# Optimization experiments

Measured on AMD Instinct MI355X. Metric: run time of the kernel, lower is better.

The kernel has to match this reference:

```python
"""Interleaved hybrid decoder trunk: 4 pre-RMSNorm residual layers.
Even layers use a causal Conformer convolution module, odd layers use a causal
multi-scale pooling mixer (PoolFormer style). Every layer then cross-attends
(4 heads) into 256 fixed memory tokens and applies a dense squared-ReLU MLP.
A final RMSNorm closes the trunk.

Inputs : x   (BATCH, SEQ, D_MODEL) float32
         mem (BATCH, MEM_LEN, D_MODEL) float32, plus learned parameters.
Output : (BATCH, SEQ, D_MODEL)
"""
import math
import jax, jax.numpy as jnp
from jax import lax

D_MODEL = 1024
BATCH = 8
SEQ = 2048
DEPTH = 4

MEM_LEN = 256
N_MIXERS = 2
N_CONV_LAYERS = (DEPTH + 1) // 2
N_POOL_LAYERS = DEPTH // 2
N_XHEADS = 4
XHEAD_DIM = D_MODEL // N_XHEADS
D_FF = 4 * D_MODEL
CONV_WIDTH = 31
POOL_WINDOWS = (2, 4, 8, 16)
N_POOL_GROUPS = len(POOL_WINDOWS)
POOL_GROUP_DIM = D_MODEL // N_POOL_GROUPS
RMS_EPS = 1e-6
LN_EPS = 1e-5


def rmsnorm(x, g):
    xf = x.astype(jnp.float32)
    y = xf * lax.rsqrt(jnp.mean(xf * xf, axis=-1, keepdims=True) + RMS_EPS)
    return (y * g.astype(jnp.float32)).astype(x.dtype)


def layernorm(x, g, b):
    xf = x.astype(jnp.float32)
    mu = jnp.mean(xf, axis=-1, keepdims=True)
    var = jnp.mean(jnp.square(xf - mu), axis=-1, keepdims=True)
    y = (xf - mu) * lax.rsqrt(var + LN_EPS)
    return (y * g.astype(jnp.float32) + b.astype(jnp.float32)).astype(x.dtype)


def conv_mixer(h, w_in, b_in, w_dw, b_dw, ln_g, ln_b, w_out, b_out):
    u = h @ w_in + b_in
    a, gate = jnp.split(u, 2, axis=-1)
    u = a * jax.nn.sigmoid(gate)
    u = lax.conv_general_dilated(
        u, w_dw[:, None, :].astype(u.dtype),
        window_strides=(1,), padding=[(CONV_WIDTH - 1, 0)],
        dimension_numbers=("NWC", "WIO", "NWC"),
        feature_group_count=D_MODEL) + b_dw
    u = jax.nn.silu(layernorm(u, ln_g, ln_b))
    return u @ w_out + b_out


def pool_mixer(h, w_pool, scale):
    B, S, D = h.shape
    hf = h.astype(jnp.float32)
    cs = jnp.cumsum(hf, axis=1)
    count = jnp.arange(1, S + 1, dtype=jnp.float32)
    groups = []
    for g, w in enumerate(POOL_WINDOWS):
        sl = slice(g * POOL_GROUP_DIM, (g + 1) * POOL_GROUP_DIM)
        c = cs[..., sl]
        lagged = jnp.pad(c, ((0, 0), (w, 0), (0, 0)))[:, :S]
        mean = (c - lagged) / jnp.minimum(count, float(w))[None, :, None]
        groups.append(mean - hf[..., sl])
    p = jnp.stack(groups, axis=2).astype(h.dtype)
    y = jnp.einsum("bsgc,gcd->bsgd", p, w_pool).reshape(B, S, D)
    return y * scale


def mem_cross_attn(h, memn, wq, wk, wv, wo):
    B, S, D = h.shape
    q = (h @ wq).reshape(B, S, N_XHEADS, XHEAD_DIM)
    k = (memn @ wk).reshape(B, MEM_LEN, N_XHEADS, XHEAD_DIM)
    v = (memn @ wv).reshape(B, MEM_LEN, N_XHEADS, XHEAD_DIM)
    s = jnp.einsum("bshd,bmhd->bhsm", q, k).astype(jnp.float32) * (1.0 / math.sqrt(XHEAD_DIM))
    p = jax.nn.softmax(s, axis=-1).astype(v.dtype)
    o = jnp.einsum("bhsm,bmhd->bshd", p, v).reshape(B, S, D)
    return o @ wo


def sqrelu_mlp(h, w1, w2):
    return jnp.square(jax.nn.relu(h @ w1)) @ w2


def setup_inputs(seed: int = 0) -> dict:
    key = jax.random.key(seed)
    ks = jax.random.split(key, 24)
    D = D_MODEL
    nrm = lambda k, shape, fan_in: jax.random.normal(k, shape, jnp.float32) * (fan_in ** -0.5)
    gain = lambda k, shape: 1.0 + 0.05 * jax.random.normal(k, shape, jnp.float32)
    small = lambda k, shape: 0.02 * jax.random.normal(k, shape, jnp.float32)
    return {
        "x": jax.random.normal(ks[0], (BATCH, SEQ, D), jnp.float32),
        "mem": jax.random.normal(ks[1], (BATCH, MEM_LEN, D), jnp.float32),
        "mem_norm": gain(ks[2], (D,)),
        "norm_mix": gain(ks[3], (DEPTH, D)),
        "norm_xattn": gain(ks[4], (DEPTH, D)),
        "norm_mlp": gain(ks[5], (DEPTH, D)),
        "conv_w_in": nrm(ks[6], (N_CONV_LAYERS, D, 2 * D), D),
        "conv_b_in": small(ks[7], (N_CONV_LAYERS, 2 * D)),
        "conv_w_dw": nrm(ks[8], (N_CONV_LAYERS, CONV_WIDTH, D), CONV_WIDTH),
        "conv_b_dw": small(ks[9], (N_CONV_LAYERS, D)),
        "conv_ln_g": gain(ks[10], (N_CONV_LAYERS, D)),
        "conv_ln_b": small(ks[11], (N_CONV_LAYERS, D)),
        "conv_w_out": nrm(ks[12], (N_CONV_LAYERS, D, D), D),
        "conv_b_out": small(ks[13], (N_CONV_LAYERS, D)),
        "pool_w": nrm(ks[14], (N_POOL_LAYERS, N_POOL_GROUPS, POOL_GROUP_DIM, POOL_GROUP_DIM), POOL_GROUP_DIM),
        "pool_scale": gain(ks[15], (N_POOL_LAYERS, D)),
        "xattn_wq": nrm(ks[16], (DEPTH, D, D), D),
        "xattn_wk": nrm(ks[17], (DEPTH, D, D), D),
        "xattn_wv": nrm(ks[18], (DEPTH, D, D), D),
        "xattn_wo": nrm(ks[19], (DEPTH, D, D), D),
        "mlp_w1": nrm(ks[20], (DEPTH, D, D_FF), D),
        "mlp_w2": nrm(ks[21], (DEPTH, D_FF, D), D_FF),
        "final_norm": gain(ks[22], (D,)),
    }


def reference(x, mem, mem_norm, norm_mix, norm_xattn, norm_mlp,
              conv_w_in, conv_b_in, conv_w_dw, conv_b_dw, conv_ln_g, conv_ln_b,
              conv_w_out, conv_b_out, pool_w, pool_scale,
              xattn_wq, xattn_wk, xattn_wv, xattn_wo, mlp_w1, mlp_w2, final_norm):
    memn = rmsnorm(mem, mem_norm)
    for i in range(DEPTH):
        j = i // N_MIXERS
        h = rmsnorm(x, norm_mix[i])
        if i % N_MIXERS == 0:
            x = x + conv_mixer(h, conv_w_in[j], conv_b_in[j], conv_w_dw[j], conv_b_dw[j],
                               conv_ln_g[j], conv_ln_b[j], conv_w_out[j], conv_b_out[j])
        else:
            x = x + pool_mixer(h, pool_w[j], pool_scale[j])
        x = x + mem_cross_attn(rmsnorm(x, norm_xattn[i]), memn,
                               xattn_wq[i], xattn_wk[i], xattn_wv[i], xattn_wo[i])
        x = x + sqrelu_mlp(rmsnorm(x, norm_mlp[i]), mlp_w1[i], mlp_w2[i])
    return rmsnorm(x, final_norm)
```

## Files before the change

### kernel.hip

```cpp
#include <hip/hip_runtime.h>
#include <hip/hip_cooperative_groups.h>
#include <cstdio>
#include <cstdint>
namespace cg = cooperative_groups;

#ifndef MK_PER_PHASE
#define MK_PER_PHASE 0
#endif

#ifndef LAST_PH
#define LAST_PH 99
#endif
#define LAS __attribute__((address_space(3)))
typedef unsigned short bf16_t;
typedef short bf16x8 __attribute__((ext_vector_type(8)));
typedef float f32x4 __attribute__((ext_vector_type(4)));
typedef float f32x2 __attribute__((ext_vector_type(2)));
typedef unsigned u32x4 __attribute__((ext_vector_type(4)));
typedef unsigned u32x2 __attribute__((ext_vector_type(2)));

constexpr int D = 1024, NB = 8, SEQ = 2048, M = NB * SEQ, FF = 4096, MEML = 256, MEMR = NB * MEML, CW = 31;
constexpr float RMS_EPS = 1e-6f, LN_EPS = 1e-5f;
constexpr float LOG2E = 1.4426950408889634f;
typedef unsigned long long u64;
// ... 34 lines not shown

struct Unit { int pm, pn; };
struct Gemm { const bf16_t* A; const bf16_t* Bt; int lda, ldb, K; long a_pm, a_pn, b_pn, b_b; };

struct Order {
    int nM, nN, nwg, G, c;
    __device__ __forceinline__ void init(int nM_, int nN_, int G_, int c_) { nM = nM_; nN = nN_; nwg = nM * nN; G = G_; c = c_; }
    __device__ __forceinline__ bool next(int i, Unit& u) const {
        const long L = (long)i * G + c; if (L >= nwg) return false;
        int wgid = (int)L; { const int q = nwg / NXCD, r = nwg % NXCD, xcd = wgid % NXCD, off = wgid / NXCD; wgid = (xcd < r ? xcd * (q + 1) : r * (q + 1) + (xcd - r) * q) + off; }
        const int nig = WGM * nN, gid = wgid / nig, fm = gid * WGM, gsz = (nM - fm) < WGM ? (nM - fm) : WGM;
        u.pm = fm + ((wgid % nig) % gsz); u.pn = (wgid % nig) / gsz; return true;
    }
};


struct EpiBf {
    bf16_t* O; int ldc; const u64* ssq; float cs; int act;
    __device__ __forceinline__ void operator()(f32x4 (&acc)[2][2][4][2], const Unit& u, int wid, int lane_) const {
        int lane = lane_; asm volatile("" : "+v"(lane));
        const int wr = wid >> 2, wc = wid & 3, fr = lane & 15, fq = lane >> 4;
        const int row0 = u.pm * BM + wr * 64 + fr, col0 = u.pn * BM + wc * 32 + 8 * fq;
#pragma unroll
        for (int ai = 0; ai < 2; ++ai)
#pragma unroll
            for (int m = 0; m < 4; ++m) {
                const int r = row0 + ai * HALF + m * 16;
                float rs = cs; if (ssq) rs *= rstd_of(ssq[r]);
                bf16_t* rowp = O + (size_t)r * ldc + col0;
#pragma unroll
                for (int bj = 0; bj < 2; ++bj) {
                    f32x4 v0 = acc[ai][bj][m][0] * rs, v1 = acc[ai][bj][m][1] * rs;
                    if (act) {
#pragma unroll
                        for (int j = 0; j < 4; ++j) { const float a = fmaxf(v0[j], 0.f), b = fmaxf(v1[j], 0.f); v0[j] = a * a; v1[j] = b * b; }
                    }
                    u32x4 w; w.x = cvt_pk_bf16(v0[0], v0[1]); w.y = cvt_pk_bf16(v0[2], v0[3]); w.z = cvt_pk_bf16(v1[0], v1[1]); w.w = cvt_pk_bf16(v1[2], v1[3]);
                    *(u32x4*)(rowp + bj * HALF) = w;
                }
            }
    }
};
struct EpiGlu {
    bf16_t* O; const float* bias; const u64* ssq;
    __device__ __forceinline__ void operator()(f32x4 (&acc)[2][2][4][2], const Unit& u, int wid, int lane_) const {
        int lane = lane_; asm volatile("" : "+v"(lane));
        const int wr = wid >> 2, wc = wid & 3, fr = lane & 15, fq = lane >> 4;
        const int row0 = u.pm * BM + wr * 64 + fr, ch0 = u.pn * HALF + wc * 32 + 8 * fq;
        f32x4 ba[2], bg[2];
#pragma unroll
        for (int n = 0; n < 2; ++n) { ba[n] = *(const f32x4*)(bias + ch0 + 4 * n); bg[n] = *(const f32x4*)(bias + D + ch0 + 4 * n); }
#pragma unroll
        for (int ai = 0; ai < 2; ++ai)
#pragma unroll
            for (int m = 0; m < 4; ++m) {
                const int r = row0 + ai * HALF + m * 16;
                const float rs = rstd_of(ssq[r]);
                f32x4 o[2];
#pragma unroll
                for (int n = 0; n < 2; ++n) {
                    const f32x4 a = acc[ai][0][m][n] * rs + ba[n], g = acc[ai][1][m][n] * rs + bg[n];
#pragma unroll
                    for (int j = 0; j < 4; ++j) o[n][j] = a[j] * __builtin_amdgcn_rcpf(1.0f + __builtin_amdgcn_exp2f(-g[j] * LOG2E));
                }
                u32x4 w; w.x = cvt_pk_bf16(o[0][0], o[0][1]); w.y = cvt_pk_bf16(o[0][2], o[0][3]); w.z = cvt_pk_bf16(o[1][0], o[1][1]); w.w = cvt_pk_bf16(o[1][2], o[1][3]);
                *(u32x4*)(O + (size_t)r * D + ch0) = w;
            }
    }
};
struct EpiRes {
    bf16_t* xb; const float* bias; u64* ssq_next;
    __device__ __forceinline__ void operator()(f32x4 (&acc)[2][2][4][2], const Unit& u, int wid, int lane_) const {
        int lane = lane_; asm volatile("" : "+v"(lane));
        const int wr = wid >> 2, wc = wid & 3, fr = lane & 15, fq = lane >> 4;
        const int row0 = u.pm * BM + wr * 64 + fr, col0 = u.pn * BM + wc * 32 + 8 * fq;
        f32x4 bv[2][2];
#pragma unroll
        for (int bj = 0; bj < 2; ++bj)
#pragma unroll
            for (int n = 0; n < 2; ++n) bv[bj][n] = bias ? *(const f32x4*)(bias + col0 + bj * HALF + 4 * n) : (f32x4){0.f, 0.f, 0.f, 0.f};
#pragma unroll
        for (int ai = 0; ai < 2; ++ai)
#pragma unroll
            for (int m = 0; m < 4; ++m) {
                const int r = row0 + ai * HALF + m * 16; const size_t off = (size_t)r * D + col0;
                float ss = 0.f;
#pragma unroll
                for (int bj = 0; bj < 2; ++bj) {
                    const u32x4 xo = *(const u32x4*)(xb + off + bj * HALF);
                    f32x4 x0 = (f32x4){bf_lo(xo.x), bf_hi(xo.x), bf_lo(xo.y), bf_hi(xo.y)}, x1 = (f32x4){bf_lo(xo.z), bf_hi(xo.z), bf_lo(xo.w), bf_hi(xo.w)};
                    x0 += acc[ai][bj][m][0] + bv[bj][0]; x1 += acc[ai][bj][m][1] + bv[bj][1];
                    u32x4 w; w.x = cvt_pk_bf16(x0[0], x0[1]); w.y = cvt_pk_bf16(x0[2], x0[3]); w.z = cvt_pk_bf16(x1[0], x1[1]); w.w = cvt_pk_bf16(x1[2], x1[3]);
                    *(u32x4*)(xb + off + bj * HALF) = w;
                    x0 = (f32x4){bf_lo(w.x), bf_hi(w.x), bf_lo(w.y), bf_hi(w.y)}; x1 = (f32x4){bf_lo(w.z), bf_hi(w.z), bf_lo(w.w), bf_hi(w.w)};
                    ss += (x0[0] * x0[0] + x0[1] * x0[1]) + (x0[2] * x0[2] + x0[3] * x0[3]) + (x1[0] * x1[0] + x1[1] * x1[1]) + (x1[2] * x1[2] + x1[3] * x1[3]);
                }
                ss += shx(ss, lane, 16); ss += shx(ss, lane, 32);
                if (fq == 0) __hip_atomic_fetch_add(ssq_next + r, (u64)(ss * SSQ_SCALE), __ATOMIC_RELAXED, __HIP_MEMORY_SCOPE_AGENT);
            }
    }
};
struct EpiSoftmax {
    bf16_t* P; LAS f32x2* ex;
    __device__ __forceinline__ void operator()(f32x4 (&acc)[2][2][4][2], const Unit& u, int wid, int lane_) const {
        int lane = lane_; asm volatile("" : "+v"(lane));
        const int wr = wid >> 2, wc = wid & 3, fr = lane & 15, fq = lane >> 4;
        const int row0 = u.pm * BM + wr * 64 + fr, col0 = u.pn * BM + wc * 32 + 8 * fq;
        float mxs[2][4];
#pragma unroll
        for (int ai = 0; ai < 2; ++ai)
#pragma unroll
            for (int m = 0; m < 4; ++m) {
                float mx = -3.0e38f;
#pragma unroll
                for (int bj = 0; bj < 2; ++bj)
#pragma unroll
                    for (int n = 0; n < 2; ++n) { const f32x4 v = acc[ai][bj][m][n]; mx = fmaxf(mx, fmaxf(fmaxf(v[0], v[1]), fmaxf(v[2], v[3]))); }
                mx = fmaxf(mx, shx(mx, lane, 16)); mx = fmaxf(mx, shx(mx, lane, 32));
                float l = 0.f;
#pragma unroll
                for (int bj = 0; bj < 2; ++bj)
#pragma unroll
                    for (int n = 0; n < 2; ++n) { f32x4 v = acc[ai][bj][m][n];
#pragma unroll
                        for (int j = 0; j < 4; ++j) { v[j] = __builtin_amdgcn_exp2f((v[j] - mx) * LOG2E); l += v[j]; }
                        acc[ai][bj][m][n] = v; }
                l += shx(l, lane, 16); l += shx(l, lane, 32);
                mxs[ai][m] = mx;
                if (fq == 0) ex[(ai * HALF + wr * 64 + m * 16 + fr) * 4 + wc] = (f32x2){mx, l};
            }
        asm volatile("s_waitcnt lgkmcnt(0)" ::: "memory"); __builtin_amdgcn_s_barrier(); asm volatile("" ::: "memory");
#pragma unroll
        for (int ai = 0; ai < 2; ++ai)
#pragma unroll
            for (int m = 0; m < 4; ++m) {
                const int lr = ai * HALF + wr * 64 + m * 16 + fr;
                const f32x2 a = ex[lr * 4 + 0], b = ex[lr * 4 + 1], c = ex[lr * 4 + 2], d = ex[lr * 4 + 3];
                const float MX = fmaxf(fmaxf(a.x, b.x), fmaxf(c.x, d.x));
                const float L = a.y * __builtin_amdgcn_exp2f((a.x - MX) * LOG2E) + b.y * __builtin_amdgcn_exp2f((b.x - MX) * LOG2E)
                              + c.y * __builtin_amdgcn_exp2f((c.x - MX) * LOG2E) + d.y * __builtin_amdgcn_exp2f((d.x - MX) * LOG2E);
                const float f = __builtin_amdgcn_exp2f((mxs[ai][m] - MX) * LOG2E) / L;
                bf16_t* rowp = P + (size_t)(row0 + ai * HALF + m * 16) * D + col0;
#pragma unroll
                for (int bj = 0; bj < 2; ++bj) {
                    const f32x4 v0 = acc[ai][bj][m][0] * f, v1 = acc[ai][bj][m][1] * f;
                    u32x4 w; w.x = cvt_pk_bf16(v0[0], v0[1]); w.y = cvt_pk_bf16(v0[2], v0[3]); w.z = cvt_pk_bf16(v1[0], v1[1]); w.w = cvt_pk_bf16(v1[2], v1[3]);
                    *(u32x4*)(rowp + bj * HALF) = w;
                }
            }
        asm volatile("s_waitcnt lgkmcnt(0)" ::: "memory"); __builtin_amdgcn_s_barrier(); asm volatile("" ::: "memory");
    }
};

__device__ __forceinline__ void glds_s(const char* sbase, unsigned voff, unsigned lds_dst) {
    asm volatile("s_mov_b32 m0, %2\n\ts_nop 0\n\tglobal_load_lds_dwordx4 %0, %1" :: "v"(voff), "s"(sbase), "s"(lds_dst) : "memory", "m0");
}
template <class Epi, bool ALIGN_EPI>
__device__ __forceinline__ void gemm_phase(LAS unsigned char* lds, const Gemm g, const Order& S, const Epi& E, const int tid) {
    const int wid = __builtin_amdgcn_readfirstlane(tid >> 6), lane = tid & 63, wr = wid >> 2, wc = wid & 3, fr = lane & 15, fq = lane >> 4;
    const int nt = g.K / BK;
    unsigned voffA[2], voffB[2];
#pragma unroll
    for (int i = 0; i < 2; ++i) { int R, C; stage_rc(tid * 16 + i * 8192, R, C); const int Rb = (R & ~31) + perm32(R & 31);
        voffA[i] = (unsigned)(R * g.lda + C) * 2u; voffB[i] = (unsigned)(Rb * g.ldb + C) * 2u; }
    const size_t kstep = (size_t)(BK * 2);
    const size_t hstepA = (size_t)HALF * g.lda * 2, hstepB = (size_t)HALF * g.ldb * 2;
    const unsigned ldsbase = (unsigned)(size_t)lds + (unsigned)wid * 1024u;
    const int aoff = lds_byte(wr * 64 + fr, fq * 8), boff = lds_byte(wc * 32 + fr, fq * 8);
#define PG8_SA(b, h) (((b) * 2 + (h)) * HTB)
#define PG8_SB(b, h) ((4 + (b) * 2 + (h)) * HTB)
#define PG8_STAGE(bufoff, gbase, voff) do { _Pragma("unroll") for (int _i = 0; _i < 2; ++_i) \
        glds_s((const char*)(gbase), (voff)[_i], ldsbase + (unsigned)((bufoff) + _i * 8192)); } while (0)
#define PG8_LDA(dst, b, h) do { _Pragma("unroll") for (int m = 0; m < 4; ++m) _Pragma("unroll") for (int k = 0; k < 2; ++k) dst[m][k] = *(const LAS bf16x8*)(lds + PG8_SA(b, h) + aoff + m * 2048 + k * 1024); } while (0)
#define PG8_LDB(dst, b, h) do { _Pragma("unroll") for (int n = 0; n < 2; ++n) _Pragma("unroll") for (int k = 0; k < 2; ++k) dst[n][k] = *(const LAS bf16x8*)(lds + PG8_SB(b, h) + boff + n * 2048 + k * 1024); } while (0)
#define PG8_MMA(ai, bj, At, Bt) do { __builtin_amdgcn_s_setprio(1); _Pragma("unroll") for (int m = 0; m < 4; ++m) _Pragma("unroll") for (int n = 0; n < 2; ++n) _Pragma("unroll") for (int k = 0; k < 2; ++k) \
        acc[ai][bj][m][n] = __builtin_amdgcn_mfma_f32_16x16x32_bf16(Bt[n][k], At[m][k], acc[ai][bj][m][n], 0, 0, 0); __builtin_amdgcn_s_setprio(0); } while (0)
#define PG8_WAIT_V(n) asm volatile("s_waitcnt vmcnt(" #n ")" ::: "memory")
#define PG8_WAIT_L(n) asm volatile("s_waitcnt lgkmcnt(" #n ")" ::: "memory")
#define PG8_BAR __builtin_amdgcn_s_barrier()
#define PG8_SCHED __builtin_amdgcn_sched_barrier(0)
#define PG8_ABASE(u) ((const char*)(g.A + (size_t)(u).pm * g.a_pm + (size_t)(u).pn * g.a_pn))
#define PG8_BBASE(u) ((const char*)(g.Bt + (size_t)(u).pn * g.b_pn + (size_t)((u).pm >> 3) * g.b_b))
    Unit cur, nxt; int ui = 0;
    if (!S.next(0, cur)) return;
    f32x4 acc[2][2][4][2];
#pragma unroll
    for (int a = 0; a < 2; ++a)
#pragma unroll
        for (int b = 0; b < 2; ++b)
#pragma unroll
            for (int m = 0; m < 4; ++m)
#pragma unroll
                for (int n = 0; n < 2; ++n) acc[a][b][m][n] = (f32x4){0.f, 0.f, 0.f, 0.f};
    bf16x8 At[4][2], B0[2][2], B1[2][2];
    const char* cA = PG8_ABASE(cur); const char* cB = PG8_BBASE(cur);
    PG8_STAGE(PG8_SB(0, 0), cB, voffB); PG8_STAGE(PG8_SB(0, 1), cB + hstepB, voffB); PG8_STAGE(PG8_SA(0, 0), cA, voffA); PG8_STAGE(PG8_SA(0, 1), cA + hstepA, voffA);
    if (wr == 1) PG8_BAR;
    PG8_WAIT_V(2); PG8_BAR;
    PG8_STAGE(PG8_SB(1, 0), cB + kstep, voffB); PG8_STAGE(PG8_SA(1, 0), cA + kstep, voffA); PG8_STAGE(PG8_SB(1, 1), cB + hstepB + kstep, voffB);
    PG8_WAIT_V(6); PG8_BAR;
    for (;;) {
        const bool has_next = S.next(ui + 1, nxt);
        const char* nA = has_next ? PG8_ABASE(nxt) : cA; const char* nB = has_next ? PG8_BBASE(nxt) : cB;
        for (int t = 0; t < nt; t += 2) {
            const bool last = (t == nt - 2);
            const char* a1 = cA + (size_t)(t + 1) * kstep;
            const char* a2 = last ? nA : cA + (size_t)(t + 2) * kstep; const char* b2 = last ? nB : cB + (size_t)(t + 2) * kstep;
            const char* a3 = a2 + kstep; const char* b3 = b2 + kstep;
            PG8_LDB(B0, 0, 0); PG8_LDB(B1, 0, 1); PG8_SCHED; PG8_LDA(At, 0, 0); PG8_STAGE(PG8_SA(1, 1), a1 + hstepA, voffA);
            PG8_WAIT_V(8); PG8_WAIT_L(0); PG8_BAR; PG8_MMA(0, 0, At, B0); PG8_MMA(0, 1, At, B1); PG8_BAR; PG8_SCHED;
            PG8_LDA(At, 0, 1); PG8_STAGE(PG8_SB(0, 0), b2, voffB); PG8_STAGE(PG8_SB(0, 1), b2 + hstepB, voffB); PG8_STAGE(PG8_SA(0, 0), a2, voffA);
            PG8_WAIT_V(8); PG8_WAIT_L(0); PG8_BAR; PG8_MMA(1, 0, At, B0); PG8_MMA(1, 1, At, B1); PG8_BAR; PG8_SCHED;
            PG8_LDB(B0, 1, 0); PG8_LDB(B1, 1, 1); PG8_SCHED; PG8_LDA(At, 1, 0); PG8_STAGE(PG8_SA(0, 1), a2 + hstepA, voffA);
            PG8_WAIT_V(8); PG8_WAIT_L(0); PG8_BAR; PG8_MMA(0, 0, At, B0); PG8_MMA(0, 1, At, B1); PG8_BAR; PG8_SCHED;
            PG8_LDA(At, 1, 1); PG8_STAGE(PG8_SB(1, 0), b3, voffB); PG8_STAGE(PG8_SB(1, 1), b3 + hstepB, voffB); PG8_STAGE(PG8_SA(1, 0), a3, voffA);
            PG8_WAIT_V(8); PG8_WAIT_L(0); PG8_BAR; PG8_MMA(1, 0, At, B0); PG8_MMA(1, 1, At, B1); PG8_BAR; PG8_SCHED;
        }
        if constexpr (ALIGN_EPI) { if (wr == 0) PG8_BAR; }
        E(acc, cur, wid, lane);
        if (!has_next) break;
#pragma unroll
        for (int a = 0; a < 2; ++a)
#pragma unroll
            for (int b = 0; b < 2; ++b)
#pragma unroll
                for (int m = 0; m < 4; ++m)
#pragma unroll
                    for (int n = 0; n < 2; ++n) acc[a][b][m][n] = (f32x4){0.f, 0.f, 0.f, 0.f};
        cur = nxt; cA = nA; cB = nB; ++ui;
        if constexpr (ALIGN_EPI) { if (wr == 1) PG8_BAR; }
    }
    PG8_WAIT_V(0);
    if constexpr (!ALIGN_EPI) { if (wr == 0) PG8_BAR; }
    PG8_BAR;
#undef PG8_SA
#undef PG8_SB
#undef PG8_STAGE
#undef PG8_LDA
#undef PG8_LDB
#undef PG8_MMA
#undef PG8_WAIT_V
#undef PG8_WAIT_L
#undef PG8_BAR
#undef PG8_SCHED
#undef PG8_ABASE
#undef PG8_BBASE
}
}

struct TrItem { const float* W; int ldw, src_n0, k0; bf16_t* WT; int ldt, dst_n0; const float* rs; const float* cs; };
__device__ __forceinline__ void tr_load(const TrItem& d, float (&v)[32], int lane) {
    const float* wp = d.W + (size_t)(d.k0 + (lane >> 5)) * d.ldw + d.src_n0 + (lane & 31);
#pragma unroll
    for (int i = 0; i < 32; ++i) v[i] = wp[(size_t)(2 * i) * d.ldw];
}
__device__ __forceinline__ void tr_finish(const TrItem& d, const float (&v)[32], LAS float* scr, int lane) {
    const float csv = d.cs ? d.cs[d.src_n0 + (lane & 31)] : 1.0f;
#pragma unroll
    for (int i = 0; i < 32; ++i) { const int kk = 2 * i + (lane >> 5); float t = v[i]; if (d.rs) t *= d.rs[d.k0 + kk]; scr[kk * 33 + (lane & 31)] = t * csv; }
    asm volatile("s_waitcnt lgkmcnt(0)" ::: "memory");
    const int c = lane & 7;
#pragma unroll
    for (int j = 0; j < 4; ++j) { const int n = (lane >> 3) + 8 * j; const LAS float* s = scr + (8 * c) * 33 + n;
        u32x4 o; o.x = cvt_pk_bf16(s[0 * 33], s[1 * 33]); o.y = cvt_pk_bf16(s[2 * 33], s[3 * 33]); o.z = cvt_pk_bf16(s[4 * 33], s[5 * 33]); o.w = cvt_pk_bf16(s[6 * 33], s[7 * 33]);
        *(u32x4*)(d.WT + (size_t)(d.dst_n0 + n) * d.ldt + d.k0 + 8 * c) = o; }
    asm volatile("s_waitcnt lgkmcnt(0)" ::: "memory");
}
__device__ __forceinline__ bool conv_mat(int& r, const float* W, int K, int N, bf16_t* WT, const float* rs, const float* cs, bool glu, TrItem& d) {
    const int nblk = N / 32, items = (K / 64) * nblk;
    if (r >= items) { r -= items; return false; }
    const int kb = r / nblk, nb = r % nblk, n0 = nb * 32;
    d.W = W; d.ldw = N; d.src_n0 = glu ? ((n0 >> 8) * 128 + (n0 & 127) + ((n0 >> 7) & 1) * D) : n0; d.k0 = kb * 64; d.WT = WT; d.ldt = K; d.dst_n0 = n0; d.rs = rs; d.cs = cs;
    return true;
}

struct Args { const float* in[23]; float* out; unsigned char* ws; int lo, hi; };
typedef LAS const unsigned long long* PtrTab;
__device__ __forceinline__ const float* inptr(PtrTab tab, int k) {
    const unsigned long long v = tab[k];
    return (const float*)(((unsigned long long)(unsigned)__builtin_amdgcn_readfirstlane((int)(v >> 32)) << 32) | (unsigned long long)(unsigned)__builtin_amdgcn_readfirstlane((int)v));
}
#define INP(k) inptr(tab, (k))

__device__ __forceinline__ void decode_item(PtrTab tab, unsigned char* ws_, int i, int it, TrItem& d) {
    int r = it;
    if (i < 0) { constexpr int I1 = (D / 64) * (D / 32); const int mtx = it / I1, l = mtx & 3; r = it % I1;
        conv_mat(r, (mtx < 4 ? INP(17) : INP(18)) + (size_t)l * D * D, D, D, (bf16_t*)(ws_ + (mtx < 4 ? WS_WKT : WS_WVT)) + (size_t)l * D * D, nullptr, nullptr, false, d); return; }
    unsigned char* lw = ws_ + WS_LW + (size_t)(i & 1) * LW_SET; const int j = i >> 1;
    if (!(i & 1)) {
        if (conv_mat(r, INP(6) + (size_t)j * D * 2 * D, D, 2 * D, (bf16_t*)(lw + LW_WIN), INP(3) + i * D, nullptr, true, d)) return;
        if (conv_mat(r, INP(12) + (size_t)j * D * D, D, D, (bf16_t*)(lw + LW_WOUT), nullptr, nullptr, false, d)) return;
    } else {
        const int g = r >> 5;
        if (g < 4) { r &= 31; conv_mat(r, INP(14) + ((size_t)j * 4 + g) * 65536, 256, 256, (bf16_t*)(lw + LW_WIN) + (size_t)g * 65536, nullptr, INP(15) + j * D + g * 256, false, d); return; }
        r -= 128;
    }
    if (conv_mat(r, INP(16) + (size_t)i * D * D, D, D, (bf16_t*)(lw + LW_WQ), INP(4) + i * D, nullptr, false, d)) return;
    if (conv_mat(r, INP(19) + (size_t)i * D * D, D, D, (bf16_t*)(lw + LW_WO), nullptr, nullptr, false, d)) return;
    if (conv_mat(r, INP(20) + (size_t)i * D * FF, D, FF, (bf16_t*)(lw + LW_W1), INP(5) + i * D, nullptr, false, d)) return;
    conv_mat(r, INP(21) + (size_t)i * FF * D, FF, D, (bf16_t*)(lw + LW_W2), nullptr, nullptr, false, d);
}
__device__ __forceinline__ void convert_job(PtrTab tab, unsigned char* ws_, int i, LAS float* scr, int gw, int NGW, int lane) {
    const int I_MIX = !(i & 1) ? (D / 64) * (2 * D / 32) + (D / 64) * (D / 32) : 4 * (256 / 64) * (256 / 32);
    const int NITEMS = (i < 0) ? 8 * (D / 64) * (D / 32) : I_MIX + 2 * (D / 64) * (D / 32) + 2 * (D / 64) * (FF / 32);
    int it = gw; if (it >= NITEMS) return;
    TrItem d0; float v0[32];
    decode_item(tab, ws_, i, it, d0); tr_load(d0, v0, lane);
    for (;;) {
        const int it2 = it + NGW; const bool has = it2 < NITEMS;
        TrItem d1; float v1[32];
        if (has) { decode_item(tab, ws_, i, it2, d1); tr_load(d1, v1, lane); }
        tr_finish(d0, v0, scr, lane);
        if (!has) break;
        d0 = d1; it = it2;
#pragma unroll
        for (int q = 0; q < 32; ++q) v0[q] = v1[q];
    }
}

__device__ __forceinline__ void dw_phase(const bf16_t* GLU, bf16_t* V, const float* wdw, const float* bdw, const float* lng, const float* lnb, LAS float* red, int bid, int G, int tid) {
    const int lane = tid & 63, wave = tid >> 6;
    f32x2 wk[CW];
#pragma unroll
    for (int k = 0; k < CW; ++k) wk[k] = *(const f32x2*)(wdw + k * D + 2 * tid);
    const f32x2 bd = *(const f32x2*)(bdw + 2 * tid), lg = *(const f32x2*)(lng + 2 * tid), lb = *(const f32x2*)(lnb + 2 * tid);
    const unsigned* G32 = (const unsigned*)GLU; unsigned* V32 = (unsigned*)V;
    LAS f32x2* part = (LAS f32x2*)red;
    LAS f32x2* stat = (LAS f32x2*)(red + 256);
    const int ustart = (G == 256) ? (bid & 7) * 128 + (bid >> 3) * 4 : bid, ustep = (G == 256) ? 1 : G, uend = (G == 256) ? ustart + 4 : M / 16;
    unsigned raw[46];
    if (ustart < uend) { const int t0 = (ustart & 127) * 16; int vb = (ustart * 16 - 30) * 512 + tid; asm volatile("" : "+v"(vb));
#pragma unroll
        for (int r = 0; r < 46; ++r) raw[r] = (t0 - 30 + r >= 0) ? G32[vb + r * 512] : 0u; }
    for (int unit = ustart; unit < uend; unit += ustep) {
        const int t0 = (unit & 127) * 16, rowbase = unit * 16;
        f32x2 win[46];
#pragma unroll
        for (int r = 0; r < 46; ++r) win[r] = (f32x2){bf_lo(raw[r]), bf_hi(raw[r])};
        f32x2 o[16];
#pragma unroll
        for (int t = 0; t < 16; ++t) { f32x2 a = bd;
#pragma unroll
            for (int k = 0; k < CW; ++k) a = __builtin_elementwise_fma(wk[k], win[t + k], a);
            o[t] = a; }
        if (unit + ustep < uend) { const int nu = unit + ustep, nt0 = (nu & 127) * 16; int vb = (nu * 16 - 30) * 512 + tid; asm volatile("" : "+v"(vb));
#pragma unroll
            for (int r = 0; r < 46; ++r) raw[r] = (nt0 - 30 + r >= 0) ? G32[vb + r * 512] : 0u; }
#pragma unroll
        for (int t = 0; t < 16; ++t) {
            const float s1 = wave_sum(o[t].x + o[t].y, lane), s2 = wave_sum(o[t].x * o[t].x + o[t].y * o[t].y, lane);
            if (lane == 0) part[wave * 16 + t] = (f32x2){s1, s2};
        }
        asm volatile("s_waitcnt lgkmcnt(0)" ::: "memory"); __builtin_amdgcn_s_barrier(); asm volatile("" ::: "memory");
        if (tid < 16) { float s1 = 0.f, s2 = 0.f;
#pragma unroll
            for (int w = 0; w < 8; ++w) { const f32x2 p = part[w * 16 + tid]; s1 += p.x; s2 += p.y; }
            const float mean = s1 * (1.0f / D), var = fmaxf(s2 * (1.0f / D) - mean * mean, 0.f);
            stat[tid] = (f32x2){mean, rsqrtf(var + LN_EPS)}; }
        asm volatile("s_waitcnt lgkmcnt(0)" ::: "memory"); __builtin_amdgcn_s_barrier(); asm volatile("" ::: "memory");
#pragma unroll
        for (int t = 0; t < 16; ++t) {
            const f32x2 st = stat[t];
            float y0 = (o[t].x - st.x) * st.y * lg.x + lb.x, y1 = (o[t].y - st.x) * st.y * lg.y + lb.y;
            y0 = y0 * __builtin_amdgcn_rcpf(1.0f + __builtin_amdgcn_exp2f(-y0 * LOG2E)); y1 = y1 * __builtin_amdgcn_rcpf(1.0f + __builtin_amdgcn_exp2f(-y1 * LOG2E));
            V32[(size_t)(rowbase + t) * 512 + tid] = cvt_pk_bf16(y0, y1);
        }
        asm volatile("s_waitcnt lgkmcnt(0)" ::: "memory"); __builtin_amdgcn_s_barrier(); asm volatile("" ::: "memory");
    }
}

template <int W>
__device__ __forceinline__ void pl_unit(const bf16_t* XBs, const u64* ssq, bf16_t* PP, int rowbase, int t0, int tid, f32x2 g) {
    float h0[31], h1[31];
#pragma unroll
    for (int r = 16 - W; r < 31; ++r) {
        const int t = t0 - 15 + r;
        if (t >= 0) { const int row = rowbase - 15 + r; const float rs = rstd_of(ssq[row]);
            const unsigned v = ((const unsigned*)XBs)[(size_t)row * 512 + tid]; h0[r] = bf_lo(v) * rs * g.x; h1[r] = bf_hi(v) * rs * g.y; }
        else { h0[r] = 0.f; h1[r] = 0.f; }
    }
    unsigned* P32 = (unsigned*)PP;
#pragma unroll
    for (int t = 0; t < 16; ++t) {
        float s0 = 0.f, s1 = 0.f;
#pragma unroll
        for (int j = 0; j < W; ++j) { s0 += h0[15 + t - j]; s1 += h1[15 + t - j]; }
        const int cnt = (t0 + t + 1) < W ? (t0 + t + 1) : W; const float inv = 1.0f / (float)cnt;
        P32[(size_t)(rowbase + t) * 512 + tid] = cvt_pk_bf16(s0 * inv - h0[15 + t], s1 * inv - h1[15 + t]);
    }
}
__device__ __forceinline__ void pl_phase(const bf16_t* X, const u64* ssq, const float* gain, bf16_t* PP, int bid, int G, int tid) {
    const f32x2 g = *(const f32x2*)(gain + 2 * tid); const int grp = __builtin_amdgcn_readfirstlane(tid >> 7);
    const int ustart = (G == 256) ? (bid & 7) * 128 + (bid >> 3) * 4 : bid, ustep = (G == 256) ? 1 : G, uend = (G == 256) ? ustart + 4 : M / 16;
    for (int unit = ustart; unit < uend; unit += ustep) {
        const int t0 = (unit & 127) * 16, rowbase = unit * 16;
        if (grp == 0) pl_unit<2>(X, ssq, PP, rowbase, t0, tid, g);
        else if (grp == 1) pl_unit<4>(X, ssq, PP, rowbase, t0, tid, g);
        else if (grp == 2) pl_unit<8>(X, ssq, PP, rowbase, t0, tid, g);
        else pl_unit<16>(X, ssq, PP, rowbase, t0, tid, g);
    }
}

#define XB_TMO      128
#define XB_XCNT(j)  (256  + 64 * (j))
#define XB_XSUB(j)  (1280 + 64 * (j))
#define XB_XGEN(j)  (2304 + 64 * (j))
#define XB_TOP      3328
#define XB_TOPGEN   3392
#define XB_LSUB(j)  (3456 + 64 * (j))
#define XB_LGEN(j)  (4480 + 64 * (j))
#define XB_GMASK(j) (5504 + (j))
#define XCD_BAR_WORDS 5632
#define XB_SPIN_CAP (1u << 18)
__device__ __forceinline__ unsigned xb_ld(unsigned* p)              { return __hip_atomic_load(p, __ATOMIC_RELAXED, __HIP_MEMORY_SCOPE_AGENT); }
__device__ __forceinline__ unsigned xb_add(unsigned* p, unsigned v) { return __hip_atomic_fetch_add(p, v, __ATOMIC_RELAXED, __HIP_MEMORY_SCOPE_AGENT); }
__device__ __forceinline__ unsigned xb_xcc_id() { return (unsigned)__builtin_amdgcn_s_getreg((3 << 11) | 20) & 0xFu; }
#define XB_SPIN(cond, bar) do { unsigned _sp = 0; while (cond) { __builtin_amdgcn_s_sleep(1); \
    if ((++_sp & 255u) == 0u) { if (xb_ld(&(bar)[XB_TMO])) break; if (_sp > XB_SPIN_CAP) { atomicAdd(&(bar)[XB_TMO], 1u); break; } } } } while (0)
struct XcdBarrier { unsigned* bar; unsigned x; volatile LAS unsigned* st; };
__device__ __forceinline__ void xcd_barrier_complete(unsigned* bar, unsigned x, unsigned& nloc, unsigned& nx) {
    const unsigned G = gridDim.x * gridDim.y * gridDim.z;
    unsigned sum, cnt, mine, sp = 0u;
    for (;;) {
        sum = 0u; cnt = 0u; mine = 0u;
#pragma unroll
        for (unsigned j = 0; j < 16; ++j) { const unsigned c = xb_ld(&bar[XB_XCNT(j)]); sum += c; cnt += (c > 0u) ? 1u : 0u; mine = (j == x) ? c : mine; }
        if (sum == G) break;
        __builtin_amdgcn_s_sleep(1);
        if ((++sp & 255u) == 0u) { if (xb_ld(&bar[XB_TMO])) break; if (sp > XB_SPIN_CAP) { atomicAdd(&bar[XB_TMO], 1u); break; } }
    }
    nloc = mine > 0u ? mine : 1u; nx = cnt > 0u ? cnt : 1u;
}
__device__ __forceinline__ void xcd_barrier(unsigned* bar_, volatile LAS unsigned* st_) {
    XcdBarrier b; b.bar = bar_; b.st = st_; b.x = xb_xcc_id();
    asm volatile("s_waitcnt vmcnt(0)" ::: "memory");
    __syncthreads();
    if (threadIdx.x == 0) {
        unsigned* bar = b.bar;
        __builtin_amdgcn_s_waitcnt(0);
        unsigned nloc = b.st[0], nx = b.st[1];
        if (nloc == 0u) { xcd_barrier_complete(bar, b.x, nloc, nx); b.st[0] = nloc; b.st[1] = nx; }
        const unsigned old = xb_add(&bar[XB_XSUB(b.x)], 1u);
        const unsigned gen = old / nloc;
        if (old + 1u == (gen + 1u) * nloc) {
            __builtin_amdgcn_fence(__ATOMIC_RELEASE, "agent");
            asm volatile("s_waitcnt vmcnt(0)" ::: "memory");
            const unsigned og = xb_add(&bar[XB_TOP], 1u);
            const unsigned tg = og / nx;
            if (og + 1u == (tg + 1u) * nx) xb_add(&bar[XB_TOPGEN], 1u);
            else XB_SPIN(xb_ld(&bar[XB_TOPGEN]) == tg, bar);
            __builtin_amdgcn_fence(__ATOMIC_ACQUIRE, "agent");
            xb_add(&bar[XB_XGEN(b.x)], 1u);
            asm volatile("s_waitcnt vmcnt(0)" ::: "memory");
        } else {
            XB_SPIN(xb_ld(&bar[XB_XGEN(b.x)]) == gen, bar);
            __builtin_amdgcn_fence(__ATOMIC_ACQUIRE, "agent");
            asm volatile("s_waitcnt vmcnt(0)" ::: "memory");
        }
    }
    __syncthreads();
}

__device__ __forceinline__ void xcd_local_barrier(unsigned* bar, unsigned grp, unsigned nloc) {
    asm volatile("s_waitcnt vmcnt(0)" ::: "memory");
    __syncthreads();
    if (threadIdx.x == 0) {
        __builtin_amdgcn_s_waitcnt(0);
        const unsigned old = xb_add(&bar[XB_LSUB(grp)], 1u);
        const unsigned gen = old / nloc;
        if (old + 1u == (gen + 1u) * nloc) xb_add(&bar[XB_LGEN(grp)], 1u);
        else XB_SPIN(xb_ld(&bar[XB_LGEN(grp)]) == gen, bar);
        __builtin_amdgcn_fence(__ATOMIC_ACQUIRE, "agent");
        asm volatile("s_waitcnt vmcnt(0)" ::: "memory");
    }
    __syncthreads();
}

enum { K_PRO = 0, K_KV, K_G1, K_DW, K_G2, K_PL, K_GP, K_GQ, K_S, K_PV, K_WO, K_UP, K_DOWN, K_FINAL };
constexpr int N_PHASES = 2 + 2 * 17 + 1;
__host__ __device__ __forceinline__ void decode_phase(int ph, int& kind, int& layer) {
    if (ph == 0) { kind = K_PRO; layer = 0; return; }
    if (ph == 1) { kind = K_KV; layer = 0; return; }
    if (ph == N_PHASES - 1) { kind = K_FINAL; layer = 0; return; }
    const int q = ph - 2, pair = q / 17, r = q % 17;
    if (r < 9) { layer = 2 * pair; kind = (r < 3) ? (K_G1 + r) : (K_GQ + (r - 3)); }
    else { layer = 2 * pair + 1; const int s = r - 9; kind = (s < 2) ? (K_PL + s) : (K_GQ + (s - 2)); }
}

__global__ void __launch_bounds__(512, 2) fwd_megakernel(Args args) {
    extern __shared__ __attribute__((aligned(16))) unsigned char lds_raw[];
    LAS unsigned char* lds = (LAS unsigned char*)lds_raw;
    const int G = gridDim.x, bid = blockIdx.x;
    const int wave_s = __builtin_amdgcn_readfirstlane(threadIdx.x >> 6);
    unsigned char* ws = args.ws;
    u64* SSQ = (u64*)(ws + WS_SSQ);
    float* X = args.out;
    bf16_t* XB = (bf16_t*)(ws + WS_XB);
    bf16_t* KALL = (bf16_t*)(ws + WS_KALL); bf16_t* VT = (bf16_t*)(ws + WS_VT);
    bf16_t* S0 = (bf16_t*)(ws + WS_S0); bf16_t* S1 = (bf16_t*)(ws + WS_S1); bf16_t* S2 = (bf16_t*)(ws + WS_S2); bf16_t* HM = (bf16_t*)(ws + WS_H);
    LAS float* exf = (LAS float*)(lds + EX_OFF);
    if (threadIdx.x < 4) ((volatile LAS unsigned*)(lds + BARST_OFF))[threadIdx.x] = 0u;
    if (threadIdx.x == 0) {
#pragma unroll
        for (int k = 0; k < 23; ++k) ((LAS unsigned long long*)(lds + PTAB_OFF))[k] = (unsigned long long)args.in[k];
    }
    __syncthreads();
    PtrTab tab = (PtrTab)(lds + PTAB_OFF);
    if (threadIdx.x == 0) {
        unsigned* bar0 = (unsigned*)(args.ws + WS_BAR); const unsigned x = xb_xcc_id();
        (void)xb_add(bar0 + XB_XCNT(x), 1u); (void)__hip_atomic_fetch_or(bar0 + XB_GMASK(bid & 7), 1u << x, __ATOMIC_RELAXED, __HIP_MEMORY_SCOPE_AGENT);
    }
    if (args.lo < 0) cg::this_grid().sync();

#pragma unroll 1
    for (int ph = args.lo; ph < args.hi; ++ph) {
        int lane; asm volatile("v_mbcnt_lo_u32_b32 %0, -1, 0\n\tv_mbcnt_hi_u32_b32 %0, -1, %0" : "=v"(lane));
        const int wave = wave_s, tid = wave * 64 + lane;
        const int gw = bid * 8 + wave, NGW = G * 8;
        LAS float* scr = (LAS float*)(lds + wave * 16384);
        int kind, i; decode_phase(ph, kind, i);
        if (ph >= LAST_PH && ph < N_PHASES - 1) kind = -1;
        const int j = i >> 1;
        unsigned char* lw = ws + WS_LW + (size_t)(i & 1) * LW_SET;
        switch (kind) {
        case K_PRO: {
            for (int u = bid * 512 + tid; u < 12 * M / 2; u += G * 512) ((u32x4*)(SSQ + M))[u] = (u32x4){0u, 0u, 0u, 0u};
            convert_job(tab, ws, -1, scr, gw, NGW, lane);
            for (int m = gw; m < MEMR; m += NGW) {
                const f32x4* xr = (const f32x4*)(INP(1) + (size_t)m * D) + lane; f32x4 v[4]; float s = 0.f;
#pragma unroll
                for (int q = 0; q < 4; ++q) { v[q] = xr[64 * q]; s += (v[q].x * v[q].x + v[q].y * v[q].y) + (v[q].z * v[q].z + v[q].w * v[q].w); }
                const float rs = rsqrtf(wave_sum(s, lane) * (1.0f / D) + RMS_EPS);
                u32x2* o8 = (u32x2*)((bf16_t*)(ws + WS_MEMN) + (size_t)m * D) + lane;
#pragma unroll
                for (int q = 0; q < 4; ++q) { const f32x4 gq = ((const f32x4*)INP(2))[lane + 64 * q]; u32x2 w; w.x = cvt_pk_bf16(v[q].x * rs * gq.x, v[q].y * rs * gq.y); w.y = cvt_pk_bf16(v[q].z * rs * gq.z, v[q].w * rs * gq.w); o8[64 * q] = w; }
            }
            for (int m = gw; m < M; m += NGW) {
                const f32x4* xr = (const f32x4*)(INP(0) + (size_t)m * D) + lane; f32x4 v[4]; float s = 0.f;
                u32x2* o8 = (u32x2*)(XB + (size_t)m * D) + lane;
#pragma unroll
                for (int q = 0; q < 4; ++q) { v[q] = xr[64 * q]; u32x2 w; w.x = cvt_pk_bf16(v[q].x, v[q].y); w.y = cvt_pk_bf16(v[q].z, v[q].w); o8[64 * q] = w;
                    const float a = bf_lo(w.x), b = bf_hi(w.x), c = bf_lo(w.y), d = bf_hi(w.y); s += (a * a + b * b) + (c * c + d * d); }
                s = wave_sum(s, lane);
                if (lane == 0) SSQ[m] = (u64)(s * SSQ_SCALE);
            }
            convert_job(tab, ws, 0, scr, gw, NGW, lane);
        } break;
        case K_KV: {
            {
                pg8::Gemm g{(const bf16_t*)(ws + WS_MEMN), (const bf16_t*)(ws + WS_WKT), D, D, D, 256L * D, 0, 256L * D, 0};
                pg8::Order S; S.init(MEMR / 256, 4 * D / 256, G, bid);
                pg8::EpiBf E{KALL, 4 * D, nullptr, 1.0f, 0};
                pg8::gemm_phase<pg8::EpiBf, true>(lds, g, S, E, tid);
            }
            {
                pg8::Gemm g{(const bf16_t*)(ws + WS_WVT), (const bf16_t*)(ws + WS_MEMN), D, D, D, 256L * D, 0, 256L * D, 0};
                pg8::Order S; S.init(4 * D / 256, MEMR / 256, G, (bid + G / 2) % G);
                pg8::EpiBf E{VT, MEMR, nullptr, 1.0f, 0};
                pg8::gemm_phase<pg8::EpiBf, true>(lds, g, S, E, tid);
            }
        } break;
        case K_G1: {
            pg8::Gemm g{XB, (const bf16_t*)(lw + LW_WIN), D, D, D, 256L * D, 0, 256L * D, 0};
            pg8::Order S; S.init(M / 256, 2 * D / 256, G, bid);
            pg8::EpiGlu E{S0, INP(7) + j * 2 * D, SSQ + (size_t)(3 * i) * M};
            pg8::gemm_phase<pg8::EpiGlu, true>(lds, g, S, E, tid);
        } break;
        case K_DW: {
            dw_phase(S0, S1, INP(8) + (size_t)j * CW * D, INP(9) + j * D, INP(10) + j * D, INP(11) + j * D, exf, bid, G, tid);
        } break;
        case K_PL: {
            pl_phase(XB, SSQ + (size_t)(3 * i) * M, INP(3) + i * D, S0, bid, G, tid);
        } break;
        case K_G2: case K_GP: case K_WO: case K_DOWN: {
            pg8::Gemm g; pg8::EpiRes E; E.xb = XB; E.bias = nullptr;
            if (kind == K_G2) { g = pg8::Gemm{S1, (const bf16_t*)(lw + LW_WOUT), D, D, D, 256L * D, 0, 256L * D, 0}; E.bias = INP(13) + j * D; E.ssq_next = SSQ + (size_t)(3 * i + 1) * M; }
            else if (kind == K_GP) { g = pg8::Gemm{S0, (const bf16_t*)(lw + LW_WIN), D, 256, 256, 256L * D, 256, 65536, 0}; E.ssq_next = SSQ + (size_t)(3 * i + 1) * M; }
            else if (kind == K_WO) { g = pg8::Gemm{S2, (const bf16_t*)(lw + LW_WO), D, D, D, 256L * D, 0, 256L * D, 0}; E.ssq_next = SSQ + (size_t)(3 * i + 2) * M; }
            else { g = pg8::Gemm{HM, (const bf16_t*)(lw + LW_W2), FF, FF, FF, 256L * FF, 0, 256L * FF, 0}; E.ssq_next = SSQ + (size_t)(3 * i + 3) * M; }
            pg8::Order S; S.init(M / 256, D / 256, G, bid);
            pg8::gemm_phase<pg8::EpiRes, true>(lds, g, S, E, tid);
        } break;
        case K_GQ: case K_UP: case K_PV: {
            pg8::Gemm g; pg8::EpiBf E; int nN = D / 256;
            if (kind == K_GQ) { g = pg8::Gemm{XB, (const bf16_t*)(lw + LW_WQ), D, D, D, 256L * D, 0, 256L * D, 0}; E = pg8::EpiBf{S0, D, SSQ + (size_t)(3 * i + 1) * M, 0.0625f, 0}; }
            else if (kind == K_UP) { g = pg8::Gemm{XB, (const bf16_t*)(lw + LW_W1), D, D, D, 256L * D, 0, 256L * D, 0}; E = pg8::EpiBf{HM, FF, SSQ + (size_t)(3 * i + 2) * M, 1.0f, 1}; nN = FF / 256; }
            else { g = pg8::Gemm{S1, VT + (size_t)i * D * MEMR, D, MEMR, 256, 256L * D, 256, 256L * MEMR, 256}; E = pg8::EpiBf{S2, D, nullptr, 1.0f, 0}; }
            pg8::Order S; S.init(M / 256, nN, G, bid);
            pg8::gemm_phase<pg8::EpiBf, true>(lds, g, S, E, tid);
            if (kind == K_PV && i + 1 < 4) convert_job(tab, ws, i + 1, scr, gw, NGW, lane);
        } break;
        case K_S: {
            pg8::Gemm g{S0, KALL + (size_t)i * D, D, 4 * D, 256, 256L * D, 256, 256, 256L * 4 * D};
            pg8::Order S; S.init(M / 256, D / 256, G, bid);
            pg8::EpiSoftmax E{S1, (LAS f32x2*)exf};
            pg8::gemm_phase<pg8::EpiSoftmax, true>(lds, g, S, E, tid);
        } break;
        case K_FINAL: {
            for (int m = gw; m < M; m += NGW) {
                f32x4* xr = (f32x4*)(X + (size_t)m * D) + lane; const u32x2* xi = (const u32x2*)(XB + (size_t)m * D) + lane; f32x4 v[4]; float s = 0.f;
#pragma unroll
                for (int q = 0; q < 4; ++q) { const u32x2 w = xi[64 * q]; v[q] = (f32x4){bf_lo(w.x), bf_hi(w.x), bf_lo(w.y), bf_hi(w.y)}; s += (v[q].x * v[q].x + v[q].y * v[q].y) + (v[q].z * v[q].z + v[q].w * v[q].w); }
                const float rs = rsqrtf(wave_sum(s, lane) * (1.0f / D) + RMS_EPS);
#pragma unroll
                for (int q = 0; q < 4; ++q) { const f32x4 gq = ((const f32x4*)INP(22))[lane + 64 * q]; f32x4 o = v[q] * rs; o.x *= gq.x; o.y *= gq.y; o.z *= gq.z; o.w *= gq.w; xr[64 * q] = o; }
            }
        } break;
        }
        if (ph + 1 < args.hi) {
            unsigned* bar = (unsigned*)(args.ws + WS_BAR); volatile LAS unsigned* st = (volatile LAS unsigned*)(lds + BARST_OFF);
            if (kind == K_GQ || kind == K_S) {
                asm volatile("s_waitcnt vmcnt(0)" ::: "memory"); __syncthreads();
                if (threadIdx.x == 0) { __builtin_amdgcn_fence(__ATOMIC_ACQUIRE, "agent"); asm volatile("s_waitcnt vmcnt(0)" ::: "memory"); }
                __syncthreads();
            } else if (ph <= 1 || kind == K_DOWN || st[2] != 1u) {
                xcd_barrier(bar, st);
                if (ph == 1) {
                    if (threadIdx.x == 0) { bool pure = (G == 256 && st[0] == 32u && st[1] == 8u);
#pragma unroll
                        for (int g8 = 0; g8 < 8; ++g8) pure = pure && (__builtin_popcount(xb_ld(bar + XB_GMASK(g8))) == 1);
                        st[2] = pure ? 1u : 2u; }
                    __syncthreads();
                }
            } else xcd_local_barrier(bar, (unsigned)(bid & 7), 32u);
        }
    }
}

extern "C" void kernel_launch(void* const* d_in, const int* in_sizes, int n_in, void* d_out, int out_size, void* d_ws, size_t ws_size, hipStream_t stream) {
    static int grid = 0;
    if (grid == 0) {
        if (n_in != 23 || out_size != M * D || ws_size < WS_END) { fprintf(stderr, "kernel_launch: unexpected problem (n_in %d out %d ws %zu)\n", n_in, out_size, ws_size); grid = -1; return; }
        int dev = 0, cus = 0, per_cu = 0;
        hipGetDevice(&dev); hipDeviceGetAttribute(&cus, hipDeviceAttributeMultiprocessorCount, dev);
        hipFuncSetAttribute((const void*)fwd_megakernel, hipFuncAttributeMaxDynamicSharedMemorySize, LDS_BYTES);
        if (hipOccupancyMaxActiveBlocksPerMultiprocessor(&per_cu, (const void*)fwd_megakernel, 512, LDS_BYTES) != hipSuccess || per_cu < 1) { fprintf(stderr, "kernel_launch: occupancy query gave %d\n", per_cu); per_cu = 1; }
        (void)hipGetLastError();
        grid = cus * per_cu;
    }
    if (grid < 0) return;
    (void)hipMemsetAsync((unsigned char*)d_ws + WS_BAR, 0, XCD_BAR_WORDS * 4, stream);
    Args a{};
    for (int i = 0; i < 23; ++i) a.in[i] = (const float*)d_in[i];
    a.out = (float*)d_out; a.ws = (unsigned char*)d_ws;
#if MK_PER_PHASE
    for (int ph = 0; ph < N_PHASES; ++ph) { a.lo = ph; a.hi = ph + 1; hipLaunchKernelGGL(fwd_megakernel, dim3(grid), dim3(512), LDS_BYTES, stream, a); }
#else
    a.lo = 0; a.hi = N_PHASES;
    void* kargs[] = {&a};
    hipError_t e = hipLaunchCooperativeKernel((const void*)fwd_megakernel, dim3(grid), dim3(512), kargs, LDS_BYTES, stream);
    if (e != hipSuccess) fprintf(stderr, "cooperative launch failed: %s (grid %d)\n", hipGetErrorString(e), grid);
#endif
}
```

Before: 1.962 ms.

## Rewrite pooling mixer as sliding running-sum over multi-unit spans

The pooling phase now has each block process a contiguous span of four 16-row units with a running window sum, instead of re-summing W terms per output row and reloading the history for every unit. Per-row rstd is loaded once per lane and broadcast with readlane. The gain multiply now happens after the mean-minus-self subtraction rather than on every input. Smaller tweaks fold the LDS destination offset into an immediate-add inside the global_load_lds asm, and add asm barriers so grid, block and wave indices stay in scalar registers and the zero-fill does not use constant stores. Costs are more loop-carried state and a serial dependence across sub-units.

```diff
diff --git a/kernel.hip b/kernel.hip
--- a/kernel.hip
+++ b/kernel.hip
@@ -210,8 +210,9 @@
     }
 };
 
-__device__ __forceinline__ void glds_s(const char* sbase, unsigned voff, unsigned lds_dst) {
-    asm volatile("s_mov_b32 m0, %2\n\ts_nop 0\n\tglobal_load_lds_dwordx4 %0, %1" :: "v"(voff), "s"(sbase), "s"(lds_dst) : "memory", "m0");
+template <int LDSIMM, int GOFF>
+__device__ __forceinline__ void glds_s(const char* sbase, unsigned voff, unsigned ldsbase) {
+    asm volatile("s_add_u32 m0, %2, %3\n\ts_nop 0\n\tglobal_load_lds_dwordx4 %0, %1 offset:%4" :: "v"(voff), "s"(sbase), "s"(ldsbase), "i"(LDSIMM), "i"(GOFF) : "memory", "m0", "scc");
 }
 template <class Epi, bool ALIGN_EPI>
 __device__ __forceinline__ void gemm_phase(LAS unsigned char* lds, const Gemm g, const Order& S, const Epi& E, const int tid) {
@@ -227,8 +228,7 @@
     const int aoff = lds_byte(wr * 64 + fr, fq * 8), boff = lds_byte(wc * 32 + fr, fq * 8);
 #define PG8_SA(b, h) (((b) * 2 + (h)) * HTB)
 #define PG8_SB(b, h) ((4 + (b) * 2 + (h)) * HTB)
-#define PG8_STAGE(bufoff, gbase, voff) do { _Pragma("unroll") for (int _i = 0; _i < 2; ++_i) \
-        glds_s((const char*)(gbase), (voff)[_i], ldsbase + (unsigned)((bufoff) + _i * 8192)); } while (0)
+#define PG8_STAGE(bufoff, gbase, voff) do { glds_s<(bufoff), 0>((const char*)(gbase), (voff)[0], ldsbase); glds_s<(bufoff) + 8192, 0>((const char*)(gbase), (voff)[1], ldsbase); } while (0)
 #define PG8_LDA(dst, b, h) do { _Pragma("unroll") for (int m = 0; m < 4; ++m) _Pragma("unroll") for (int k = 0; k < 2; ++k) dst[m][k] = *(const LAS bf16x8*)(lds + PG8_SA(b, h) + aoff + m * 2048 + k * 1024); } while (0)
 #define PG8_LDB(dst, b, h) do { _Pragma("unroll") for (int n = 0; n < 2; ++n) _Pragma("unroll") for (int k = 0; k < 2; ++k) dst[n][k] = *(const LAS bf16x8*)(lds + PG8_SB(b, h) + boff + n * 2048 + k * 1024); } while (0)
 #define PG8_MMA(ai, bj, At, Bt) do { __builtin_amdgcn_s_setprio(1); _Pragma("unroll") for (int m = 0; m < 4; ++m) _Pragma("unroll") for (int n = 0; n < 2; ++n) _Pragma("unroll") for (int k = 0; k < 2; ++k) \
@@ -427,35 +427,58 @@
     }
 }
 
+__device__ __forceinline__ float bcast_lane(float v, int k) { return __int_as_float(__builtin_amdgcn_readlane(__float_as_int(v), k)); }
 template <int W>
-__device__ __forceinline__ void pl_unit(const bf16_t* XBs, const u64* ssq, bf16_t* PP, int rowbase, int t0, int tid, f32x2 g) {
-    float h0[31], h1[31];
-#pragma unroll
-    for (int r = 16 - W; r < 31; ++r) {
-        const int t = t0 - 15 + r;
-        if (t >= 0) { const int row = rowbase - 15 + r; const float rs = rstd_of(ssq[row]);
-            const unsigned v = ((const unsigned*)XBs)[(size_t)row * 512 + tid]; h0[r] = bf_lo(v) * rs * g.x; h1[r] = bf_hi(v) * rs * g.y; }
-        else { h0[r] = 0.f; h1[r] = 0.f; }
-    }
-    unsigned* P32 = (unsigned*)PP;
-#pragma unroll
-    for (int t = 0; t < 16; ++t) {
-        float s0 = 0.f, s1 = 0.f;
-#pragma unroll
-        for (int j = 0; j < W; ++j) { s0 += h0[15 + t - j]; s1 += h1[15 + t - j]; }
-        const int cnt = (t0 + t + 1) < W ? (t0 + t + 1) : W; const float inv = 1.0f / (float)cnt;
-        P32[(size_t)(rowbase + t) * 512 + tid] = cvt_pk_bf16(s0 * inv - h0[15 + t], s1 * inv - h1[15 + t]);
+__device__ __forceinline__ void pl_span(const bf16_t* XBs, const u64* ssq, bf16_t* PP, int unit0, int nsub, int tid, int lane, f32x2 g) {
+    const unsigned* X32 = (const unsigned*)XBs; unsigned* P32 = (unsigned*)PP;
+    const int t0 = (unit0 & 127) * 16, rowbase = unit0 * 16;
+    const bool first = (t0 == 0);
+    int vb = rowbase * 512 + tid; asm volatile("" : "+v"(vb));
+    unsigned xh[W - 1], xc[16];
+#pragma unroll
+    for (int j = 0; j < W - 1; ++j) xh[j] = X32[vb + (first ? 0 : (j - (W - 1))) * 512];
+    const int l5 = lane & 31;
+    u64 q = ssq[rowbase + (l5 < 16 ? l5 : (first ? 0 : l5 - 32))];
+#pragma unroll
+    for (int j = 0; j < 16; ++j) xc[j] = X32[vb + j * 512];
+    float rsl = rstd_of(q);
+    f32x2 hist[W - 1]; f32x2 S = (f32x2){0.f, 0.f};
+#pragma unroll
+    for (int j = 0; j < W - 1; ++j) { const float r0 = bcast_lane(rsl, 32 - (W - 1) + j), rs = first ? 0.f : r0; hist[j] = (f32x2){bf_lo(xh[j]) * rs, bf_hi(xh[j]) * rs}; S += hist[j]; }
+    constexpr float INVW = 1.0f / (float)W;
+    for (int c = 0; c < nsub; ++c) {
+        const bool more = (c + 1 < nsub);
+        f32x2 ext[W - 1 + 16];
+#pragma unroll
+        for (int j = 0; j < W - 1; ++j) ext[j] = hist[j];
+#pragma unroll
+        for (int j = 0; j < 16; ++j) { const float rs = bcast_lane(rsl, j); ext[W - 1 + j] = (f32x2){bf_lo(xc[j]) * rs, bf_hi(xc[j]) * rs}; }
+        const bool head = first && c == 0;
+#pragma unroll
+        for (int j = 0; j < 16; ++j) {
+            S += ext[W - 1 + j];
+            const float inv = head ? (1.0f / (float)((j + 1 < W) ? j + 1 : W)) : INVW;
+            const f32x2 p = (S * inv - ext[W - 1 + j]) * g;
+            P32[vb + (16 * c + j) * 512] = cvt_pk_bf16(p.x, p.y);
+            S -= ext[j];
+        }
+#pragma unroll
+        for (int j = 0; j < W - 1; ++j) hist[j] = ext[16 + j];
+        if (more) {
+#pragma unroll
+            for (int j = 0; j < 16; ++j) xc[j] = X32[vb + (16 * (c + 1) + j) * 512];
+            rsl = rstd_of(ssq[rowbase + 16 * (c + 1) + (lane & 15)]);
+        }
     }
 }
 __device__ __forceinline__ void pl_phase(const bf16_t* X, const u64* ssq, const float* gain, bf16_t* PP, int bid, int G, int tid) {
-    const f32x2 g = *(const f32x2*)(gain + 2 * tid); const int grp = __builtin_amdgcn_readfirstlane(tid >> 7);
-    const int ustart = (G == 256) ? (bid & 7) * 128 + (bid >> 3) * 4 : bid, ustep = (G == 256) ? 1 : G, uend = (G == 256) ? ustart + 4 : M / 16;
+    const f32x2 g = *(const f32x2*)(gain + 2 * tid); const int grp = __builtin_amdgcn_readfirstlane(tid >> 7), lane = tid & 63;
+    const int ustart = (G == 256) ? (bid & 7) * 128 + (bid >> 3) * 4 : bid, ustep = (G == 256) ? 4 : G, uend = (G == 256) ? ustart + 4 : M / 16, nsub = (G == 256) ? 4 : 1;
     for (int unit = ustart; unit < uend; unit += ustep) {
-        const int t0 = (unit & 127) * 16, rowbase = unit * 16;
-        if (grp == 0) pl_unit<2>(X, ssq, PP, rowbase, t0, tid, g);
-        else if (grp == 1) pl_unit<4>(X, ssq, PP, rowbase, t0, tid, g);
-        else if (grp == 2) pl_unit<8>(X, ssq, PP, rowbase, t0, tid, g);
-        else pl_unit<16>(X, ssq, PP, rowbase, t0, tid, g);
+        if (grp == 0) pl_span<2>(X, ssq, PP, unit, nsub, tid, lane, g);
+        else if (grp == 1) pl_span<4>(X, ssq, PP, unit, nsub, tid, lane, g);
+        else if (grp == 2) pl_span<8>(X, ssq, PP, unit, nsub, tid, lane, g);
+        else pl_span<16>(X, ssq, PP, unit, nsub, tid, lane, g);
     }
 }
 
@@ -548,7 +571,7 @@
 __global__ void __launch_bounds__(512, 2) fwd_megakernel(Args args) {
     extern __shared__ __attribute__((aligned(16))) unsigned char lds_raw[];
     LAS unsigned char* lds = (LAS unsigned char*)lds_raw;
-    const int G = gridDim.x, bid = blockIdx.x;
+    const int G0 = gridDim.x, bid0 = blockIdx.x, bid = bid0;
     const int wave_s = __builtin_amdgcn_readfirstlane(threadIdx.x >> 6);
     unsigned char* ws = args.ws;
     u64* SSQ = (u64*)(ws + WS_SSQ);
@@ -573,7 +596,8 @@
 #pragma unroll 1
     for (int ph = args.lo; ph < args.hi; ++ph) {
         int lane; asm volatile("v_mbcnt_lo_u32_b32 %0, -1, 0\n\tv_mbcnt_hi_u32_b32 %0, -1, %0" : "=v"(lane));
-        const int wave = wave_s, tid = wave * 64 + lane;
+        int G = G0, bid = bid0, wave = wave_s; asm volatile("" : "+s"(G), "+s"(bid), "+s"(wave));
+        const int tid = wave * 64 + lane;
         const int gw = bid * 8 + wave, NGW = G * 8;
         LAS float* scr = (LAS float*)(lds + wave * 16384);
         int kind, i; decode_phase(ph, kind, i);
@@ -582,7 +606,8 @@
         unsigned char* lw = ws + WS_LW + (size_t)(i & 1) * LW_SET;
         switch (kind) {
         case K_PRO: {
-            for (int u = bid * 512 + tid; u < 12 * M / 2; u += G * 512) ((u32x4*)(SSQ + M))[u] = (u32x4){0u, 0u, 0u, 0u};
+            { unsigned z = 0u; asm volatile("" : "+v"(z));
+              for (int u = bid * 512 + tid; u < 12 * M / 2; u += G * 512) ((u32x4*)(SSQ + M))[u] = (u32x4){z, z, z, z}; }
             convert_job(tab, ws, -1, scr, gw, NGW, lane);
             for (int m = gw; m < MEMR; m += NGW) {
                 const f32x4* xr = (const f32x4*)(INP(1) + (size_t)m * D) + lane; f32x4 v[4]; float s = 0.f;
```

Result: faster. 1.897 ms (-3.3%).
